# Kernel optimization log

Hardware: AMD Instinct MI355X
Metric: run time of the kernel (lower is better)

Reference implementation:

```python
import math
import jax, jax.numpy as jnp
from jax import lax

D_MODEL = 1024
BATCH = 8
SEQ = 2048
DEPTH = 4
DEC_BATCH = 128
DEC_SEQ = 8
PAST_LEN = 16384

SSD_HEAD_DIM = 64
SSD_HEADS = D_MODEL // SSD_HEAD_DIM
SSD_INNER = SSD_HEADS * SSD_HEAD_DIM
SSD_GROUPS = 2
SSD_STATE = 128
SSD_CONV = 4
SSD_CHUNK = 128
SSD_CONV_DIM = SSD_INNER + 2 * SSD_GROUPS * SSD_STATE
DT_MIN = 0.001
DT_MAX = 0.1
SGU_WIDTH = D_MODEL // 2
SGU_GROUPS = 4
SGU_CHUNK = 128
SGU_GW = SGU_WIDTH // SGU_GROUPS
POOL_WIDTH = D_MODEL // 2
POOL_WINDOWS = (2, 4, 8, 16)
POOL_GROUPS = len(POOL_WINDOWS)
POOL_GW = POOL_WIDTH // POOL_GROUPS
POOL_BUF = max(POOL_WINDOWS) - 1
D_FF = -(-8 * D_MODEL // (3 * 256)) * 256
PLE_DIM = 256
N_BRANCH = 3
EPS = 1e-6
O_Z = 0
O_XBC = O_Z + SSD_INNER
O_DT = O_XBC + SSD_CONV_DIM
O_UV = O_DT + SSD_HEADS
O_POOL = O_UV + 2 * SGU_WIDTH
O_GATE = O_POOL + POOL_WIDTH
IN_DIM = O_GATE + N_BRANCH * D_MODEL


def rmsnorm(x, g):
    xf = x.astype(jnp.float32)
    y = xf * lax.rsqrt(jnp.mean(xf * xf, axis=-1, keepdims=True) + EPS)
    return (y * g.astype(jnp.float32)).astype(x.dtype)


def segsum(a):
    cs = jnp.cumsum(a, axis=-1)
    diff = cs[..., :, None] - cs[..., None, :]
    T = a.shape[-1]
    mask = jnp.tril(jnp.ones((T, T), dtype=bool))
    return jnp.where(mask, diff, -jnp.inf)


def ssd_scan(xdt, da, b, c, h0):
    n, L, H, P = xdt.shape
    G, N = b.shape[2], b.shape[3]
    R = H // G
    Q = min(SSD_CHUNK, L)
    Lp = -(-L // Q) * Q
    pad = Lp - L
    if pad:
        pw = ((0, 0), (0, pad), (0, 0), (0, 0))
        xdt = jnp.pad(xdt, pw)
        b = jnp.pad(b, pw)
        c = jnp.pad(c, pw)
        da = jnp.pad(da, ((0, 0), (0, pad), (0, 0)))
    nc = Lp // Q
    X = xdt.reshape(n, nc, Q, G, R, P)
    A = da.reshape(n, nc, Q, G, R).transpose(0, 3, 4, 1, 2)
    Bc = b.reshape(n, nc, Q, G, N)
    Cc = c.reshape(n, nc, Q, G, N)
    A_cs = jnp.cumsum(A, axis=-1)
    Lmat = jnp.exp(segsum(A))
    CB = jnp.einsum('bclgn,bcsgn->bgcls', Cc, Bc)
    y_diag = jnp.einsum('bgrcls,bcsgrp->bclgrp', CB[:, :, None] * Lmat, X)
    decay_states = jnp.exp(A_cs[..., -1:] - A_cs)
    states = jnp.einsum('bclgn,bgrcl,bclgrp->bcgrpn', Bc, decay_states, X)
    states = jnp.concatenate([h0.reshape(n, 1, G, R, P, N), states], axis=1)
    chunk_tot = jnp.pad(A_cs[..., -1], ((0, 0), (0, 0), (0, 0), (1, 0)))
    decay_chunk = jnp.exp(segsum(chunk_tot))
    new_states = jnp.einsum('bgrzc,bcgrpn->bzgrpn', decay_chunk, states)
    prev_states, final = new_states[:, :-1], new_states[:, -1]
    y_off = jnp.einsum('bclgn,bcgrpn,bgrcl->bclgrp', Cc, prev_states, jnp.exp(A_cs))
    y = (y_diag + y_off).reshape(n, Lp, H, P)[:, :L]
    return y, final.reshape(n, H, P, N)


def ssd_branch(z, xbc, dt_raw, conv_buf, h0, conv_w, conv_b, dt_bias, a_log, d_skip, norm_g):
    n, L, _ = xbc.shape
    dtype = xbc.dtype
    f32 = jnp.float32
    xp = jnp.concatenate([conv_buf.astype(dtype), xbc], axis=1)
    new_conv = xp[:, -(SSD_CONV - 1):]
    acc = xp[:, 0:L] * conv_w[0]
    for k in range(1, SSD_CONV):
        acc = acc + xp[:, k:k + L] * conv_w[k]
    xbc_c = jax.nn.silu((acc + conv_b).astype(f32))
    xs = xbc_c[..., :SSD_INNER].reshape(n, L, SSD_HEADS, SSD_HEAD_DIM)
    bs = xbc_c[..., SSD_INNER:SSD_INNER + SSD_GROUPS * SSD_STATE].reshape(n, L, SSD_GROUPS, SSD_STATE)
    cs = xbc_c[..., SSD_INNER + SSD_GROUPS * SSD_STATE:].reshape(n, L, SSD_GROUPS, SSD_STATE)
    dt = jax.nn.softplus(dt_raw.astype(f32) + dt_bias.astype(f32))
    a = -jnp.exp(a_log.astype(f32))
    y, h_last = ssd_scan(xs * dt[..., None], dt * a, bs, cs, h0.astype(f32))
    y = y + d_skip.astype(f32)[:, None] * xs
    y = y.reshape(n, L, SSD_INNER) * jax.nn.silu(z.astype(f32))
    yg = y.reshape(n, L, SSD_GROUPS, SSD_INNER // SSD_GROUPS)
    yg = yg * lax.rsqrt(jnp.mean(yg * yg, axis=-1, keepdims=True) + EPS)
    y = yg.reshape(n, L, SSD_INNER) * norm_g.astype(f32)
    return y.astype(dtype), new_conv, h_last.astype(h0.dtype)


def sgu_branch(uv, ln_g, ln_b, w_sp, b_sp):
    n, L, _ = uv.shape
    dtype = uv.dtype
    f32 = jnp.float32
    a = jax.nn.gelu(uv.astype(f32))
    u, v = a[..., :SGU_WIDTH], a[..., SGU_WIDTH:]
    mu = jnp.mean(v, axis=-1, keepdims=True)
    var = jnp.mean(jnp.square(v - mu), axis=-1, keepdims=True)
    vn = (v - mu) * lax.rsqrt(var + EPS) * ln_g.astype(f32) + ln_b.astype(f32)
    Lp = -(-L // SGU_CHUNK) * SGU_CHUNK
    vp = jnp.pad(vn, ((0, 0), (0, Lp - L), (0, 0)))
    vc = vp.reshape(n, Lp // SGU_CHUNK, SGU_CHUNK, SGU_GROUPS, SGU_GW)
    wm = w_sp.astype(f32) * jnp.tril(jnp.ones((SGU_CHUNK, SGU_CHUNK), f32))
    s = jnp.einsum('gts,bcsgd->bctgd', wm, vc) + b_sp.astype(f32).T[None, None, :, :, None]
    s = s.reshape(n, Lp, SGU_WIDTH)[:, :L]
    return (u * s).astype(dtype), vn.astype(dtype)


def pool_branch(xc, buf, start, pool_w, pool_scale):
    n, L, C = xc.shape
    f32 = jnp.float32
    xf = xc.astype(f32)
    xp = jnp.concatenate([buf.astype(f32), xf], axis=1)
    new_buf = xp[:, -POOL_BUF:].astype(xc.dtype)
    cs = jnp.concatenate([jnp.zeros((n, 1, C), f32), jnp.cumsum(xp, axis=1)], axis=1)
    pos = start + jnp.arange(L)
    means = []
    for g, w in enumerate(POOL_WINDOWS):
        sl = slice(g * POOL_GW, (g + 1) * POOL_GW)
        hi = cs[:, POOL_BUF + 1:POOL_BUF + 1 + L, sl]
        lo = cs[:, POOL_BUF + 1 - w:POOL_BUF + 1 - w + L, sl]
        cnt = jnp.minimum(pos + 1, w).astype(f32)
        means.append((hi - lo) / cnt[None, :, None])
    pooled = jnp.concatenate(means, axis=-1)
    d = (pooled - xf).reshape(n, L, POOL_GROUPS, POOL_GW)
    y = jnp.einsum('blgc,gcd->blgd', d, pool_w.astype(f32)).reshape(n, L, C) * pool_scale.astype(f32)
    return y.astype(xc.dtype), new_buf


def trunk(x, p, conv_state, ssm_state, pool_state, start, W):
    (norm_mix, w_in, conv_w, conv_b, dt_bias, a_log, d_skip, ssd_norm, sgu_ln_g, sgu_ln_b,
     w_spatial, b_spatial, pool_w, pool_scale, w_br_a, w_br_b, w_br_c, w_out, norm_ffn,
     w_gate_up, w_down, norm_ple, w_ple_gate, w_ple_up, final_norm) = W
    n, L, _ = x.shape
    v_from = ((start + L - 1) // SGU_CHUNK) * SGU_CHUNK - start
    convs, ssms, pools, vrows = [], [], [], []
    for i in range(DEPTH):
        h = rmsnorm(x, norm_mix[i])
        proj = h @ w_in[i]
        ya, c_new, s_new = ssd_branch(proj[..., O_Z:O_XBC], proj[..., O_XBC:O_DT], proj[..., O_DT:O_UV],
                                      conv_state[i], ssm_state[i], conv_w[i], conv_b[i], dt_bias[i],
                                      a_log[i], d_skip[i], ssd_norm[i])
        yb, v_new = sgu_branch(proj[..., O_UV:O_POOL], sgu_ln_g[i], sgu_ln_b[i], w_spatial[i], b_spatial[i])
        yc, p_new = pool_branch(proj[..., O_POOL:O_GATE], pool_state[i], start, pool_w[i], pool_scale[i])
        g = jax.nn.sigmoid(proj[..., O_GATE:].astype(jnp.float32)).astype(x.dtype)
        merged = (g[..., :D_MODEL] * (ya @ w_br_a[i])
                  + g[..., D_MODEL:2 * D_MODEL] * (yb @ w_br_b[i])
                  + g[..., 2 * D_MODEL:] * (yc @ w_br_c[i]))
        x = x + merged @ w_out[i]
        h = rmsnorm(x, norm_ffn[i])
        gu = h @ w_gate_up[i]
        x = x + (jax.nn.silu(gu[..., :D_FF]) * gu[..., D_FF:]) @ w_down[i]
        h = rmsnorm(x, norm_ple[i])
        x = x + (p[i] @ w_ple_up[i]) * jax.nn.sigmoid(h @ w_ple_gate[i])
        convs.append(c_new)
        ssms.append(s_new)
        pools.append(p_new)
        vrows.append(v_new[:, v_from:])
    y = rmsnorm(x, final_norm)
    return y, jnp.stack(convs), jnp.stack(ssms), jnp.stack(pools), jnp.stack(vrows)


def setup_inputs(seed: int = 0) -> dict:
    key = jax.random.key(seed)
    keys = list(jax.random.split(key, 32))
    f32 = jnp.float32

    def nrm(k, shape, scale):
        return jax.random.normal(k, shape, f32) * scale

    x_prompt = nrm(keys[0], (BATCH, SEQ, D_MODEL), 1.0)
    x_sample = nrm(keys[1], (DEC_BATCH, DEC_SEQ, D_MODEL), 1.0)
    state_conv = nrm(keys[2], (DEPTH, DEC_BATCH, SSD_CONV - 1, SSD_CONV_DIM), 1.0)
    state_ssm = nrm(keys[3], (DEPTH, DEC_BATCH, SSD_HEADS, SSD_HEAD_DIM, SSD_STATE), 0.3)
    state_pool = nrm(keys[4], (DEPTH, DEC_BATCH, POOL_BUF, POOL_WIDTH), 1.0)
    p_prompt = nrm(keys[5], (DEPTH, BATCH, SEQ, PLE_DIM), 1.0)
    p_sample = nrm(keys[6], (DEPTH, DEC_BATCH, DEC_SEQ, PLE_DIM), 1.0)
    norm_mix = 1.0 + nrm(keys[7], (DEPTH, D_MODEL), 0.02)
    w_in = nrm(keys[8], (DEPTH, D_MODEL, IN_DIM), D_MODEL ** -0.5)
    conv_w = nrm(keys[9], (DEPTH, SSD_CONV, SSD_CONV_DIM), SSD_CONV ** -0.5)
    conv_b = nrm(keys[10], (DEPTH, SSD_CONV_DIM), 0.02)
    dt0 = jnp.exp(jax.random.uniform(keys[11], (DEPTH, SSD_HEADS), f32, math.log(DT_MIN), math.log(DT_MAX)))
    dt_bias = dt0 + jnp.log(-jnp.expm1(-dt0))
    a_log = jnp.log(jax.random.uniform(keys[12], (DEPTH, SSD_HEADS), f32, 1.0, 16.0))
    d_skip = 1.0 + nrm(keys[13], (DEPTH, SSD_HEADS), 0.02)
    ssd_norm = 1.0 + nrm(keys[14], (DEPTH, SSD_INNER), 0.02)
    sgu_ln_g = 1.0 + nrm(keys[15], (DEPTH, SGU_WIDTH), 0.02)
    sgu_ln_b = nrm(keys[16], (DEPTH, SGU_WIDTH), 0.02)
    w_spatial = nrm(keys[17], (DEPTH, SGU_GROUPS, SGU_CHUNK, SGU_CHUNK), SGU_CHUNK ** -0.5)
# ... rest of the reference not shown
```

## Files before the change

### kernel.hip

```cpp
#include <hip/hip_runtime.h>
#include <hip/hip_cooperative_groups.h>
#include <cstdio>
namespace cg = cooperative_groups;

#define LAS __attribute__((address_space(3)))
typedef unsigned short bf16_t;
typedef unsigned char uchar;
typedef short bf16x8 __attribute__((ext_vector_type(8)));
typedef float f32x4 __attribute__((ext_vector_type(4)));
typedef unsigned u32x4 __attribute__((ext_vector_type(4)));
typedef unsigned u32x2 __attribute__((ext_vector_type(2)));

#ifndef MULTI_LAUNCH
#define MULTI_LAUNCH 0
#endif

constexpr int MT = 17408, MPR = 16384, DM = 1024, NPROJ = 7168, NIN = 7424, DFF = 2816;
constexpr float EPS = 1e-6f;
constexpr int NTHR = 512;
constexpr int LDS_BYTES = 143360;
constexpr int C_Z = 0, C_XBC = 1024, C_U = 2560, C_V = 3072, C_POOL = 3584, C_GA = 4096, C_GB = 5120, C_GC = 6144;
constexpr size_t al256(size_t x) { return (x + 255) & ~(size_t)255; }
constexpr size_t WS_WIN = 0;
constexpr size_t WS_WBR = WS_WIN + (size_t)4 * NIN * 1024 * 2;
constexpr size_t WS_WOUT = WS_WBR + (size_t)4 * 1024 * 2048 * 2;
constexpr size_t WS_WGU = WS_WOUT + (size_t)4 * 1024 * 1024 * 2;
constexpr size_t WS_WDN = WS_WGU + (size_t)4 * 5632 * 1024 * 2;
constexpr size_t WS_WPG = WS_WDN + (size_t)4 * 1024 * 2816 * 2;
constexpr size_t WS_WPU = WS_WPG + (size_t)4 * 1024 * 1024 * 2;
constexpr size_t WS_X = WS_WPU + (size_t)4 * 1024 * 256 * 2;
constexpr size_t WS_XN = WS_X + (size_t)MT * 1024 * 4;
constexpr size_t WS_RSS = WS_XN + (size_t)MT * 1024 * 2;
constexpr size_t WS_PROJ = al256(WS_RSS + (size_t)13 * MT * 16 * 4);
constexpr size_t WS_DT = WS_PROJ + (size_t)MT * NPROJ * 2;
constexpr size_t WS_Y = WS_DT + (size_t)MT * 16 * 4;
constexpr size_t WS_SSQ = WS_Y + (size_t)MT * 2048 * 2;
constexpr size_t WS_MRG = WS_SSQ + (size_t)MT * 16 * 4;
constexpr size_t WS_ACT = WS_MRG + (size_t)MT * 1024 * 2;
constexpr size_t WS_UP = WS_ACT + (size_t)MT * DFF * 2;
constexpr size_t WS_PBF = WS_UP + (size_t)4 * MT * 1024 * 2;
constexpr size_t WS_XN2 = WS_PBF + (size_t)4 * MT * 256 * 2;
constexpr size_t WS_BAR = WS_XN2 + (size_t)MT * 1024 * 2;
constexpr size_t WS_CBC = WS_BAR + 16384;
constexpr size_t WS_END = WS_CBC + (size_t)MPR * 512 * 2;
constexpr size_t O_Y = 0;
constexpr size_t O_CONVP = (size_t)MT * 1024;
constexpr size_t O_SSMP = O_CONVP + (size_t)4 * 8 * 3 * 1536;
constexpr size_t O_POOLP = O_SSMP + (size_t)4 * 8 * 16 * 64 * 128;
constexpr size_t O_VP = O_POOLP + (size_t)4 * 8 * 15 * 512;
constexpr size_t O_CONVS = O_VP + (size_t)4 * 8 * 128 * 512;
constexpr size_t O_SSMS = O_CONVS + (size_t)4 * 128 * 3 * 1536;
constexpr size_t O_POOLS = O_SSMS + (size_t)4 * 128 * 16 * 64 * 128;
constexpr size_t O_VS = O_POOLS + (size_t)4 * 128 * 15 * 512;
constexpr size_t O_END = O_VS + (size_t)4 * 128 * 8 * 512;

struct Params {
    const float* in[32];
    float* out;
    uchar* ws;
    int ph_lo, ph_hi;
};
enum { I_XP = 0, I_XS, I_SCONV, I_SSSM, I_SPOOL, I_PP, I_PS, I_NMIX, I_WIN, I_CONVW, I_CONVB, I_DTB, I_ALOG, I_DSKIP, I_SSDN, I_LNG, I_LNB, I_WSP, I_BSP,
       I_POOLW, I_POOLS, I_WBRA, I_WBRB, I_WBRC, I_WOUT, I_NFFN, I_WGU, I_WDN, I_NPLE, I_WPG, I_WPU, I_FN };


__device__ __forceinline__ int launder_s(int i) { asm volatile("" : "+s"(i)); return i; }
__device__ __forceinline__ int launder_v(int i) { asm volatile("" : "+v"(i)); return i; }
template <class T> __device__ __forceinline__ T* launder_p(T* p) { asm volatile("" : "+s"(p)); return p; }
__device__ __forceinline__ size_t launder_z() { size_t z = 0; asm volatile("" : "+s"(z)); return z; }
typedef const float __attribute__((address_space(1)))* gcf_t;
#define PIN(i) ((const float*)(gcf_t)(P.in[launder_s(i)]))
#define TIDX launder_v((int)threadIdx.x)
#define BIDX launder_s((int)blockIdx.x)
#define GDIM launder_s((int)gridDim.x)
__device__ __forceinline__ unsigned cvt_pk_bf16(float lo, float hi) { unsigned r; asm("v_cvt_pk_bf16_f32 %0, %1, %2" : "=v"(r) : "v"(lo), "v"(hi)); return r; }
__device__ __forceinline__ float bf_lo(unsigned w) { return __uint_as_float(w << 16); }
__device__ __forceinline__ float bf_hi(unsigned w) { return __uint_as_float(w & 0xffff0000u); }
__device__ __forceinline__ float bf1(bf16_t b) { return __uint_as_float(((unsigned)b) << 16); }
__device__ __forceinline__ float frcp(float x) { return __builtin_amdgcn_rcpf(x); }
__device__ __forceinline__ float sigmoidf_(float x) { return frcp(1.0f + __expf(-x)); }
__device__ __forceinline__ float siluf_(float x) { return x * sigmoidf_(x); }
__device__ __forceinline__ float gelu_tanh(float x) { const float u = 1.5957691216057308f * (x + 0.044715f * x * x * x); return x * sigmoidf_(u); }
__device__ __forceinline__ float softplusf_(float x) {
    const float e = __expf(-fabsf(x));
    const float l = e < 0.03f ? e * (1.0f - e * (0.5f - e * (0.33333334f - e * 0.25f))) : __logf(1.0f + e);
    return fmaxf(x, 0.f) + l;
}
__device__ __forceinline__ float shx(float v, int m) { return __shfl_xor(v, m, 64); }

__device__ __forceinline__ float rownorm(const float* rssp, int row) {
    const f32x4 a = *(const f32x4*)(rssp + (size_t)row * 16), b = *(const f32x4*)(rssp + (size_t)row * 16 + 4), c = *(const f32x4*)(rssp + (size_t)row * 16 + 8), d = *(const f32x4*)(rssp + (size_t)row * 16 + 12);
    const float s = ((a[0] + a[1]) + (a[2] + a[3])) + ((b[0] + b[1]) + (b[2] + b[3])) + ((c[0] + c[1]) + (c[2] + c[3])) + ((d[0] + d[1]) + (d[2] + d[3]));
    return rsqrtf(s * (1.0f / 1024.0f) + EPS);
}
constexpr int BM = 256, BK = 64, HALF = 128, HTB = HALF * BK * 2, NXCD = 8, WGM = 8;
__device__ __forceinline__ int lds_byte(int r, int c) { const int st = (r >> 4) * 2 + (c >> 5), rr = r & 15, cc = c & 31, ob = rr * 64 + cc * 2; return st * 1024 + (ob ^ (((ob >> 9) & 1) << 5)); }
__device__ __forceinline__ void stage_rc(int b, int& R, int& C) { const int st = b / 1024, sb = b % 1024, swz = sb ^ (((sb >> 9) & 1) << 5); R = (st >> 1) * 16 + swz / 64; C = (st & 1) * 32 + (swz % 64) / 2; }

struct Unit { int pm, pn, seg, lay; };
enum { EPI_UP = 0, EPI_P1, EPI_P3, EPI_P4, EPI_P5, EPI_P6, EPI_P7 };

struct GPh {
    const bf16_t* A; const bf16_t* Bt; int lda, ldb, K, nM, nN, nseg, nlay; size_t a_lay, b_lay;
    int G, c;
    const float* rss; float* rss_next; const bf16_t* XS; bf16_t* XD; bf16_t* O; float* DT; const bf16_t* PROJ; const float* SSQ; const bf16_t* UPB;
    __device__ __forceinline__ bool next(int i, Unit& u) const {
        const int tiles = nM * nN; const long L = (long)(i / nseg) * G + c; if (L >= (long)tiles * nlay) return false;
        u.seg = i % nseg; u.lay = (int)(L / tiles); int wgid = (int)(L % tiles);
        { const int q = tiles / NXCD, r = tiles % NXCD, xcd = wgid % NXCD, off = wgid / NXCD; wgid = (xcd < r ? xcd * (q + 1) : r * (q + 1) + (xcd - r) * q) + off; }
        const int nig = WGM * nN, gid = wgid / nig, fm = gid * WGM, gsz = (nM - fm) < WGM ? (nM - fm) : WGM;
        u.pm = fm + ((wgid % nig) % gsz); u.pn = (wgid % nig) / gsz; return true;
    }
    __device__ __forceinline__ const char* pa(const Unit& u) const { return (const char*)(A + u.lay * a_lay + (size_t)u.pm * BM * lda + (size_t)u.seg * K); }
    __device__ __forceinline__ const char* pb(const Unit& u) const { return (const char*)(Bt + u.lay * b_lay + (size_t)u.pn * BM * ldb + (size_t)u.seg * K); }
};

__device__ __forceinline__ void p3_rowscale(const GPh& P, const int row, const int seg, float& rs0, float& rs1) {
    rs0 = 1.f; rs1 = 1.f;
    if (seg < 2) { const f32x4 a0 = *(const f32x4*)(P.SSQ + (size_t)row * 16), a1 = *(const f32x4*)(P.SSQ + (size_t)row * 16 + 4), b0 = *(const f32x4*)(P.SSQ + (size_t)row * 16 + 8), b1 = *(const f32x4*)(P.SSQ + (size_t)row * 16 + 12);
        rs0 = rsqrtf((a0[0] + a0[1] + a0[2] + a0[3] + a1[0] + a1[1] + a1[2] + a1[3]) * (1.0f / 512.0f) + EPS);
        rs1 = rsqrtf((b0[0] + b0[1] + b0[2] + b0[3] + b1[0] + b1[1] + b1[2] + b1[3]) * (1.0f / 512.0f) + EPS); }
}
__device__ __forceinline__ void p3_elem(const GPh& P, f32x4& v, const int row, const int col, const int seg, const float rs0, const float rs1) {
    const bf16_t* prow = P.PROJ + (size_t)row * NPROJ;
    if (seg == 0) { v = v * (rs0 * frcp(rs1)); }
    else if (seg == 1) { const u32x2 ga = *(const u32x2*)(prow + C_GA + col), gb = *(const u32x2*)(prow + C_GB + col);
        v[0] *= rs1 * bf_lo(ga.x) * frcp(bf_lo(gb.x)); v[1] *= rs1 * bf_hi(ga.x) * frcp(bf_hi(gb.x)); v[2] *= rs1 * bf_lo(ga.y) * frcp(bf_lo(gb.y)); v[3] *= rs1 * bf_hi(ga.y) * frcp(bf_hi(gb.y)); }
    else if (seg == 2) { const u32x2 ga = *(const u32x2*)(prow + C_GB + col), gb = *(const u32x2*)(prow + C_GC + col);
        v[0] *= bf_lo(ga.x) * frcp(bf_lo(gb.x)); v[1] *= bf_hi(ga.x) * frcp(bf_hi(gb.x)); v[2] *= bf_lo(ga.y) * frcp(bf_lo(gb.y)); v[3] *= bf_hi(ga.y) * frcp(bf_hi(gb.y)); }
    else { const u32x2 gc = *(const u32x2*)(prow + C_GC + col);
        u32x2 o; o.x = cvt_pk_bf16(v[0] * bf_lo(gc.x), v[1] * bf_hi(gc.x)); o.y = cvt_pk_bf16(v[2] * bf_lo(gc.y), v[3] * bf_hi(gc.y)); *(u32x2*)(P.O + (size_t)row * 1024 + col) = o; }
}
template <int EPI>
__device__ __forceinline__ void epi_row(const GPh& P, f32x4 (&a)[2][2], const int row, const int col0, const int pn, const int wc, const int fq, const int seg, const int lay) {
    if constexpr (EPI == EPI_UP) {
        bf16_t* O = P.O + (size_t)lay * MT * 1024;
#pragma unroll
        for (int bj = 0; bj < 2; ++bj)
#pragma unroll
            for (int n = 0; n < 2; ++n) { const int col = col0 + bj * HALF + n * 16; const f32x4 v = a[bj][n];
                u32x2 o; o.x = cvt_pk_bf16(v[0], v[1]); o.y = cvt_pk_bf16(v[2], v[3]); *(u32x2*)(O + (size_t)row * 1024 + col) = o; }
    } else if constexpr (EPI == EPI_P1) {
        const float r = rownorm(P.rss, row);
#pragma unroll
        for (int bj = 0; bj < 2; ++bj)
#pragma unroll
            for (int n = 0; n < 2; ++n) { const int col = col0 + bj * HALF + n * 16; f32x4 v = a[bj][n] * r;
                if (pn == 28) { if (col - NPROJ < 16) *(f32x4*)(P.DT + (size_t)row * 16 + (col - NPROJ)) = v; }
                else {
                    if (pn >= 10 && pn < 14) { v[0] = gelu_tanh(v[0]); v[1] = gelu_tanh(v[1]); v[2] = gelu_tanh(v[2]); v[3] = gelu_tanh(v[3]); }
                    else if (pn >= 16) { v[0] = sigmoidf_(v[0]); v[1] = sigmoidf_(v[1]); v[2] = sigmoidf_(v[2]); v[3] = sigmoidf_(v[3]); }
                    u32x2 o; o.x = cvt_pk_bf16(v[0], v[1]); o.y = cvt_pk_bf16(v[2], v[3]); *(u32x2*)(P.O + (size_t)row * NPROJ + col) = o; } }
    } else if constexpr (EPI == EPI_P3) {
        float rs0, rs1; p3_rowscale(P, row, seg, rs0, rs1);
#pragma unroll
        for (int bj = 0; bj < 2; ++bj)
#pragma unroll
            for (int n = 0; n < 2; ++n) p3_elem(P, a[bj][n], row, col0 + bj * HALF + n * 16, seg, rs0, rs1);
    } else if constexpr (EPI == EPI_P5) {
        const float r = rownorm(P.rss, row);
#pragma unroll
        for (int bj = 0; bj < 2; ++bj) { const f32x4 g = a[bj][0] * r, uu = a[bj][1] * r;
            const int ocol = 16 * (8 * pn + 4 * bj + wc) + 4 * fq;
            u32x2 o; o.x = cvt_pk_bf16(siluf_(g[0]) * uu[0], siluf_(g[1]) * uu[1]); o.y = cvt_pk_bf16(siluf_(g[2]) * uu[2], siluf_(g[3]) * uu[3]);
            *(u32x2*)(P.O + (size_t)row * DFF + ocol) = o; }
    } else {
        float ss = 0.f; float r7 = 0.f;
        if constexpr (EPI == EPI_P7) r7 = rownorm(P.rss, row);
#pragma unroll
        for (int bj = 0; bj < 2; ++bj)
#pragma unroll
            for (int n = 0; n < 2; ++n) { const int col = col0 + bj * HALF + n * 16; const f32x4 v = a[bj][n];
                const u32x2 xo = *(const u32x2*)(P.XS + (size_t)row * 1024 + col);
                f32x4 xv = (f32x4){bf_lo(xo.x), bf_hi(xo.x), bf_lo(xo.y), bf_hi(xo.y)};
                if constexpr (EPI == EPI_P7) { const u32x2 up = *(const u32x2*)(P.UPB + (size_t)row * 1024 + col);
                    xv[0] += bf_lo(up.x) * sigmoidf_(v[0] * r7); xv[1] += bf_hi(up.x) * sigmoidf_(v[1] * r7); xv[2] += bf_lo(up.y) * sigmoidf_(v[2] * r7); xv[3] += bf_hi(up.y) * sigmoidf_(v[3] * r7); }
                else xv += v;
                u32x2 o; o.x = cvt_pk_bf16(xv[0], xv[1]); o.y = cvt_pk_bf16(xv[2], xv[3]); *(u32x2*)(P.XD + (size_t)row * 1024 + col) = o;
                const float q0 = bf_lo(o.x), q1 = bf_hi(o.x), q2 = bf_lo(o.y), q3 = bf_hi(o.y);
                ss += q0 * q0 + q1 * q1 + q2 * q2 + q3 * q3; }
        ss += shx(ss, 16); ss += shx(ss, 32);
        if (fq == 0) P.rss_next[(size_t)row * 16 + pn * 4 + wc] = ss;
    }
}
template <int EPI>
__device__ __forceinline__ void epilogue(const GPh& P, f32x4 (&acc)[2][2][4][2], const Unit& u, int, int, int, int) {
    const int tid_ = TIDX, wid_ = tid_ >> 6, wr = wid_ >> 2, wc = wid_ & 3, fr = tid_ & 15, fq = (tid_ >> 4) & 3;
    const int row0 = u.pm * BM + wr * 64 + fr, col0 = u.pn * BM + wc * 32 + 4 * fq;
#pragma unroll
    for (int ai = 0; ai < 2; ++ai)
#pragma unroll
        for (int m = 0; m < 4; ++m) {
            const int row = row0 + ai * HALF + m * 16;
            if constexpr (EPI == EPI_P3) {
                float rs0, rs1; p3_rowscale(P, row, u.seg, rs0, rs1);
#pragma unroll
                for (int bj = 0; bj < 2; ++bj)
#pragma unroll
                    for (int n = 0; n < 2; ++n) p3_elem(P, acc[ai][bj][m][n], row, col0 + bj * HALF + n * 16, u.seg, rs0, rs1);
            } else {
                f32x4 a[2][2] = {{acc[ai][0][m][0], acc[ai][0][m][1]}, {acc[ai][1][m][0], acc[ai][1][m][1]}};
                epi_row<EPI>(P, a, row, col0, u.pn, wc, fq, u.seg, u.lay);
            }
        }
}

template <int EPI>
__device__ __forceinline__ void mini_gemm(LAS uchar* lds, const GPh& P) {
    const int tid = TIDX, wid = tid >> 6, lane = tid & 63, kh = wid >> 2, wc = wid & 3, fr = lane & 15, fq = lane >> 4;
    const int nseg = P.nseg, K = P.K, Kh = K >> 1;
    for (int su = P.c; su < 256; su += P.G) {
        const int strip = su >> 2, pn = su & 3; const int row = MPR + strip * 16 + fr;
        const bf16_t* Ap = P.A + (size_t)row * P.lda + fq * 8;
        const bf16_t* Bp = P.Bt + (size_t)(pn * 256 + wc * 32 + fr) * P.ldb + fq * 8;
        f32x4 a[2][2];
#pragma unroll
        for (int bj = 0; bj < 2; ++bj)
#pragma unroll
            for (int n = 0; n < 2; ++n) a[bj][n] = (f32x4){0.f, 0.f, 0.f, 0.f};
        __syncthreads();
        for (int seg = 0; seg < nseg; ++seg) {
            const int kbeg = seg * K + kh * Kh;
#pragma unroll 1
            for (int k0 = kbeg; k0 < kbeg + Kh; k0 += 128) {
                bf16x8 af[4], bfr[4][2][2];
#pragma unroll
                for (int s = 0; s < 4; ++s) { af[s] = *(const bf16x8*)(Ap + k0 + s * 32);
#pragma unroll
                    for (int bj = 0; bj < 2; ++bj)
#pragma unroll
                        for (int n = 0; n < 2; ++n) bfr[s][bj][n] = *(const bf16x8*)(Bp + (size_t)(bj * HALF + n * 16) * P.ldb + k0 + s * 32); }
#pragma unroll
                for (int s = 0; s < 4; ++s)
#pragma unroll
                    for (int bj = 0; bj < 2; ++bj)
#pragma unroll
                        for (int n = 0; n < 2; ++n) a[bj][n] = __builtin_amdgcn_mfma_f32_16x16x32_bf16(bfr[s][bj][n], af[s], a[bj][n], 0, 0, 0);
            }
            if (EPI == EPI_P3 && seg < 3) epi_row<EPI>(P, a, row, pn * 256 + wc * 32 + 4 * fq, pn, wc, fq, seg, 0);
        }
        LAS f32x4* xch = (LAS f32x4*)lds;
        if (kh == 1) {
#pragma unroll
            for (int bj = 0; bj < 2; ++bj)
#pragma unroll
                for (int n = 0; n < 2; ++n) xch[((wc * 4 + bj * 2 + n) * 64) + lane] = a[bj][n];
        }
        __syncthreads();
        if (kh == 0) {
#pragma unroll
            for (int bj = 0; bj < 2; ++bj)
#pragma unroll
                for (int n = 0; n < 2; ++n) a[bj][n] += xch[((wc * 4 + bj * 2 + n) * 64) + lane];
            epi_row<EPI>(P, a, row, pn * 256 + wc * 32 + 4 * fq, pn, wc, fq, nseg - 1, 0);
        }
    }
}

template <int EPI>
__device__ __forceinline__ void gemm_phase(LAS uchar* lds, const GPh& P) {
    const int tid = TIDX, wid = __builtin_amdgcn_readfirstlane(tid >> 6), lane = tid & 63, wr = wid >> 2, wc = wid & 3, fr = lane & 15, fq = lane >> 4;
    const int K = P.K, nt = K / BK;
    unsigned voffA[2], voffB[2];
#pragma unroll
    for (int i = 0; i < 2; ++i) { int R, C; stage_rc(tid * 16 + i * 8192, R, C); voffA[i] = (unsigned)(R * P.lda + C) * 2u; voffB[i] = (unsigned)(R * P.ldb + C) * 2u; }
    const size_t kstep = (size_t)(BK * 2);
    const size_t hstepA = (size_t)HALF * P.lda * 2, hstepB = (size_t)HALF * P.ldb * 2;
    const unsigned ldsw = (unsigned)wid * 1024u;
    const int aoff = lds_byte(wr * 64 + fr, fq * 8), boff = lds_byte(wc * 32 + fr, fq * 8);
#define PG8_SA(b, h) (((b) * 2 + (h)) * HTB)
#define PG8_SB(b, h) ((4 + (b) * 2 + (h)) * HTB)
#define PG8_STAGE(bufoff, gbase, voff) do { _Pragma("unroll") for (int _i = 0; _i < 2; ++_i) \
        __builtin_amdgcn_global_load_lds((const unsigned*)((const char*)(gbase) + (voff)[_i]), (LAS unsigned*)(lds + (bufoff) + ldsw + _i * 8192), 16, 0, 0); } while (0)
#define PG8_LDA(dst, b, h) do { _Pragma("unroll") for (int m = 0; m < 4; ++m) _Pragma("unroll") for (int k = 0; k < 2; ++k) dst[m][k] = *(const LAS bf16x8*)(lds + PG8_SA(b, h) + aoff + m * 2048 + k * 1024); } while (0)
#define PG8_LDB(dst, b, h) do { _Pragma("unroll") for (int n = 0; n < 2; ++n) _Pragma("unroll") for (int k = 0; k < 2; ++k) dst[n][k] = *(const LAS bf16x8*)(lds + PG8_SB(b, h) + boff + n * 2048 + k * 1024); } while (0)
#define PG8_MMA(ai, bj, At, Bt) do { __builtin_amdgcn_s_setprio(1); _Pragma("unroll") for (int m = 0; m < 4; ++m) _Pragma("unroll") for (int n = 0; n < 2; ++n) _Pragma("unroll") for (int k = 0; k < 2; ++k) \
        acc[ai][bj][m][n] = __builtin_amdgcn_mfma_f32_16x16x32_bf16(Bt[n][k], At[m][k], acc[ai][bj][m][n], 0, 0, 0); __builtin_amdgcn_s_setprio(0); } while (0)
#define PG8_WAIT_V(n) asm volatile("s_waitcnt vmcnt(" #n ")" ::: "memory")
#define PG8_WAIT_L(n) asm volatile("s_waitcnt lgkmcnt(" #n ")" ::: "memory")
#define PG8_BAR __builtin_amdgcn_s_barrier()
#define PG8_SCHED __builtin_amdgcn_sched_barrier(0)
    Unit cur, nxt; int ui = 0;
    if (!P.next(0, cur)) return;
    f32x4 acc[2][2][4][2];
#pragma unroll
    for (int a = 0; a < 2; ++a)
#pragma unroll
        for (int b = 0; b < 2; ++b)
#pragma unroll
            for (int m = 0; m < 4; ++m)
#pragma unroll
                for (int n = 0; n < 2; ++n) acc[a][b][m][n] = (f32x4){0.f, 0.f, 0.f, 0.f};
    bf16x8 At[4][2], B0[2][2], B1[2][2];
    const char* cA = P.pa(cur); const char* cB = P.pb(cur);
    PG8_STAGE(PG8_SB(0, 0), cB, voffB); PG8_STAGE(PG8_SA(0, 0), cA, voffA); PG8_STAGE(PG8_SB(0, 1), cB + hstepB, voffB); PG8_STAGE(PG8_SA(0, 1), cA + hstepA, voffA);
    if (wr == 1) PG8_BAR;
    PG8_WAIT_V(4); PG8_BAR;
    PG8_STAGE(PG8_SB(1, 0), cB + kstep, voffB); PG8_STAGE(PG8_SA(1, 0), cA + kstep, voffA); PG8_STAGE(PG8_SB(1, 1), cB + hstepB + kstep, voffB);
    PG8_WAIT_V(6); PG8_BAR;
    for (;;) {
        const bool has_next = P.next(ui + 1, nxt);
        const char* nA = has_next ? P.pa(nxt) : cA; const char* nB = has_next ? P.pb(nxt) : cB;
        for (int t = 0; t < nt; t += 2) {
            const bool last = (t == nt - 2);
            const char* a1 = cA + (size_t)(t + 1) * kstep;
            const char* a2 = last ? nA : cA + (size_t)(t + 2) * kstep; const char* b2 = last ? nB : cB + (size_t)(t + 2) * kstep;
            const char* a3 = a2 + kstep; const char* b3 = b2 + kstep;
// ... 161 lines not shown
    for (int i = 0; i < 4; ++i) S[i] = (f32x4){0.f, 0.f, 0.f, 0.f};
    const int wu = __builtin_amdgcn_readfirstlane(w);
    const bf16_t* xsrc = PROJ + (size_t)(b * 2048) * NPROJ + C_XBC;
    const float* cwp = PIN(I_CONVW) + (size_t)l * 4 * 1536; const float* cbp = PIN(I_CONVB) + (size_t)l * 1536;
    const bf16_t* CBC = (const bf16_t*)((P.ws + launder_z()) + WS_CBC);
    float dN0 = 0.f, dN1 = 0.f;
#define SSD_LD1(cc, i, dst) do { if ((i) == 0) { const int ch_ = h * 64 + wu * 8; \
            _Pragma("unroll") for (int k = 0; k < 5; ++k) { const int pos = (cc) * 128 + 2 * lane - 3 + k; \
                dst[k] = (u32x4){0u, 0u, 0u, 0u}; if (pos >= 0) dst[k] = *(const u32x4*)(xsrc + (size_t)pos * NPROJ + ch_); } } \
        else { const int cgx_ = 8 * (i) + wu; const int col_ = cgx_ < 24 ? g * 128 + (cgx_ - 8) * 8 : 256 + g * 128 + (cgx_ - 24) * 8; \
            const bf16_t* cs_ = CBC + ((size_t)b * 2048 + (cc) * 128 + 2 * lane) * 512 + col_; dst[0] = *(const u32x4*)cs_; dst[1] = *(const u32x4*)(cs_ + 512); } } while (0)
#define SSD_DTLOAD(cc) do { if (w == 0) { dN0 = DT[(size_t)(b * 2048 + (cc) * 128 + 2 * lane) * 16 + h]; dN1 = DT[(size_t)(b * 2048 + (cc) * 128 + 2 * lane + 1) * 16 + h]; } } while (0)
#define SSD_SCAL(sb) do { if (w == 0) { LAS float* acs_ = (LAS float*)(lds + L_SC + (sb) * 2048); \
            const float d0 = softplusf_(dN0 + dtb), d1 = softplusf_(dN1 + dtb); const float a0 = d0 * a_h, a1 = d1 * a_h; float inc = a0 + a1; \
            _Pragma("unroll") for (int s = 1; s < 64; s <<= 1) { const float o = __shfl_up(inc, s, 64); if (lane >= s) inc += o; } \
            const float tot = __shfl(inc, 63, 64); const float c1 = inc, c0 = inc - a1; \
            acs_[2 * lane] = c0; acs_[2 * lane + 1] = c1; acs_[128 + 2 * lane] = d0; acs_[128 + 2 * lane + 1] = d1; \
            acs_[256 + 2 * lane] = __expf(c0); acs_[256 + 2 * lane + 1] = __expf(c1); acs_[384 + 2 * lane] = __expf(tot - c0) * d0; acs_[384 + 2 * lane + 1] = __expf(tot - c1) * d1; } } while (0)
#define SSD_CONV(sb, cc) do { const int lr = 2 * launder_v(lane); const LAS float* decdt_ = (const LAS float*)(lds + L_SC + (sb) * 2048) + 384; \
        u32x4 xr[2][5]; SSD_LD1(cc, 0, xr[0]); \
        _Pragma("unroll") for (int i = 0; i < 5; ++i) { const int cgx = 8 * i + wu; const int ch_ = xbc_chan(cgx * 8, h, g); \
            if (i < 4) SSD_LD1(cc, i + 1, xr[(i + 1) & 1]); \
            float xf[5][8]; \
            _Pragma("unroll") for (int k = 0; k < (i == 0 ? 5 : 2); ++k) { const u32x4 v = xr[i & 1][k]; \
                xf[k][0] = bf_lo(v.x); xf[k][1] = bf_hi(v.x); xf[k][2] = bf_lo(v.y); xf[k][3] = bf_hi(v.y); xf[k][4] = bf_lo(v.z); xf[k][5] = bf_hi(v.z); xf[k][6] = bf_lo(v.w); xf[k][7] = bf_hi(v.w); } \
            float o0[8], o1[8]; \
            if (i == 0) { _Pragma("unroll") for (int j = 0; j < 8; ++j) { \
                const float w0 = cwp[ch_ + j], w1 = cwp[1536 + ch_ + j], w2 = cwp[3072 + ch_ + j], w3 = cwp[4608 + ch_ + j]; \
                const float bb = cbp[ch_ + j]; \
                o0[j] = siluf_(bb + w0 * xf[0][j] + w1 * xf[1][j] + w2 * xf[2][j] + w3 * xf[3][j]); \
                o1[j] = siluf_(bb + w0 * xf[1][j] + w1 * xf[2][j] + w2 * xf[3][j] + w3 * xf[4][j]); } } \
            else { _Pragma("unroll") for (int j = 0; j < 8; ++j) { o0[j] = xf[0][j]; o1[j] = xf[1][j]; } } \
            if (cgx < 8) { _Pragma("unroll") for (int j = 0; j < 8; ++j) *(LAS unsigned*)(lds + L_XT + (cgx * 8 + j) * PB + lr * 2) = cvt_pk_bf16(o0[j], o1[j]); } \
            else if (cgx < 24) { const int n0 = (cgx - 8) * 8; const float s0 = decdt_[lr], s1 = decdt_[lr + 1]; \
                u32x4 q; q.x = cvt_pk_bf16(o0[0], o0[1]); q.y = cvt_pk_bf16(o0[2], o0[3]); q.z = cvt_pk_bf16(o0[4], o0[5]); q.w = cvt_pk_bf16(o0[6], o0[7]); *(LAS u32x4*)(lds + L_BS + lr * PB + n0 * 2) = q; \
                q.x = cvt_pk_bf16(o1[0], o1[1]); q.y = cvt_pk_bf16(o1[2], o1[3]); q.z = cvt_pk_bf16(o1[4], o1[5]); q.w = cvt_pk_bf16(o1[6], o1[7]); *(LAS u32x4*)(lds + L_BS + (lr + 1) * PB + n0 * 2) = q; \
                _Pragma("unroll") for (int j = 0; j < 8; ++j) *(LAS unsigned*)(lds + L_BDT + (n0 + j) * PB + lr * 2) = cvt_pk_bf16(o0[j] * s0, o1[j] * s1); } \
            else { const int n0 = (cgx - 24) * 8; \
                u32x4 q; q.x = cvt_pk_bf16(o0[0], o0[1]); q.y = cvt_pk_bf16(o0[2], o0[3]); q.z = cvt_pk_bf16(o0[4], o0[5]); q.w = cvt_pk_bf16(o0[6], o0[7]); *(LAS u32x4*)(lds + L_CS + lr * PB + n0 * 2) = q; \
                q.x = cvt_pk_bf16(o1[0], o1[1]); q.y = cvt_pk_bf16(o1[2], o1[3]); q.z = cvt_pk_bf16(o1[4], o1[5]); q.w = cvt_pk_bf16(o1[6], o1[7]); *(LAS u32x4*)(lds + L_CS + (lr + 1) * PB + n0 * 2) = q; } } } while (0)

    __syncthreads();
    SSD_DTLOAD(0);
    SSD_SCAL(0);
    __syncthreads();
    SSD_CONV(0, 0);
#pragma unroll 1
    for (int c = 0; c < 16; ++c) {
        const int grow0 = b * 2048 + c * 128, sb = c & 1;
        LAS float* acs = (LAS float*)(lds + L_SC + sb * 2048); LAS float* dtv = acs + 128; LAS float* eacs = acs + 256;
        __syncthreads();
        if (c < 15) SSD_DTLOAD(c + 1);
        const int lrow = 16 * w + fr, row = grow0 + lrow;
        u32x2 zz[4];
#pragma unroll
        for (int ni = 0; ni < 4; ++ni) zz[ni] = *(const u32x2*)(PROJ + (size_t)row * NPROJ + C_Z + h * 64 + ni * 16 + 4 * fq);
        if (c < 15) SSD_SCAL(sb ^ 1);
        {
            f32x4 cb[8];
#pragma unroll
            for (int i = 0; i < 8; ++i) cb[i] = (f32x4){0.f, 0.f, 0.f, 0.f};
            wmma<8, 4>(lds + L_CS + w * 16 * PB, lds + L_BS, PB, cb, fr, fq);
            __syncthreads();
            const float al = acs[lrow];
#pragma unroll
            for (int ni = 0; ni < 8; ++ni) { const int s0 = ni * 16 + 4 * fq; float mv[4];
#pragma unroll
                for (int e = 0; e < 4; ++e) { const int s = s0 + e; const float dd = fminf(al - acs[s], 0.f); mv[e] = (s <= lrow) ? cb[ni][e] * __expf(dd) * dtv[s] : 0.f; }
                u32x2 o; o.x = cvt_pk_bf16(mv[0], mv[1]); o.y = cvt_pk_bf16(mv[2], mv[3]); *(LAS u32x2*)(lds + L_BS + lrow * PB + s0 * 2) = o; }
        }
        __syncthreads();
        {
            f32x4 y[4];
#pragma unroll
            for (int i = 0; i < 4; ++i) y[i] = (f32x4){0.f, 0.f, 0.f, 0.f};
            if (c > 0) { wmma<4, 4>(lds + L_CS + w * 16 * PB, lds + L_SB, PB, y, fr, fq); const float ea = eacs[lrow];
#pragma unroll
                for (int i = 0; i < 4; ++i) y[i] = y[i] * ea; }
            wmma<4, 4>(lds + L_BS + w * 16 * PB, lds + L_XT, PB, y, fr, fq);
            float ssq = 0.f;
#pragma unroll
            for (int ni = 0; ni < 4; ++ni) { const int p0 = ni * 16 + 4 * fq;
                const f32x4 ng = *(const f32x4*)(PIN(I_SSDN) + (size_t)l * 1024 + h * 64 + p0);
                float zf[4] = {bf_lo(zz[ni].x), bf_hi(zz[ni].x), bf_lo(zz[ni].y), bf_hi(zz[ni].y)}; float ov[4];
#pragma unroll
                for (int e = 0; e < 4; ++e) { const float xs = bf1(*(const LAS bf16_t*)(lds + L_XT + (p0 + e) * PB + lrow * 2)); const float v = (y[ni][e] + Dh * xs) * siluf_(zf[e]); ssq += v * v; ov[e] = v * ng[e]; }
                u32x2 o; o.x = cvt_pk_bf16(ov[0], ov[1]); o.y = cvt_pk_bf16(ov[2], ov[3]); *(u32x2*)(Y + (size_t)row * 2048 + h * 64 + p0) = o; }
            ssq += shx(ssq, 16); ssq += shx(ssq, 32);
            if (fq == 0) SSQ[(size_t)row * 16 + h] = ssq;
        }
        __syncthreads();
        {
            const float et = eacs[127];
#pragma unroll
            for (int i = 0; i < 4; ++i) S[i] = S[i] * et;
            wmma<4, 4>(lds + L_XT + (w >> 1) * 16 * PB, lds + L_BDT + (w & 1) * 64 * PB, PB, S, fr, fq);
            const int p = (w >> 1) * 16 + fr;
#pragma unroll
            for (int ni = 0; ni < 4; ++ni) { const int n0 = (w & 1) * 64 + ni * 16 + 4 * fq; u32x2 o; o.x = cvt_pk_bf16(S[ni][0], S[ni][1]); o.y = cvt_pk_bf16(S[ni][2], S[ni][3]); *(LAS u32x2*)(lds + L_SB + p * PB + n0 * 2) = o; }
        }
        __syncthreads();
        if (c < 15) SSD_CONV(sb ^ 1, c + 1);
    }
#undef SSD_LD1
#undef SSD_DTLOAD
#undef SSD_SCAL
#undef SSD_CONV
    {
        float* dst = (P.out + launder_z()) + O_SSMP + ((size_t)((l * 8 + b) * 16 + h) * 64) * 128; const int p = (w >> 1) * 16 + fr;
#pragma unroll
        for (int ni = 0; ni < 4; ++ni) { const int n0 = (w & 1) * 64 + ni * 16 + 4 * fq; *(f32x4*)(dst + (size_t)p * 128 + n0) = S[ni]; }
    }
}

__device__ __forceinline__ void ssd_sample(LAS uchar* lds, const Params& P, int l, int b, int hp) {
    const int tid = TIDX, half = tid >> 8, t8 = tid & 255, h = hp * 2 + half, g = h >> 3;
    const bf16_t* PROJ = (const bf16_t*)((P.ws + launder_z()) + WS_PROJ); const float* DT = (const float*)((P.ws + launder_z()) + WS_DT);
    bf16_t* Y = (bf16_t*)((P.ws + launder_z()) + WS_Y); float* SSQ = (float*)((P.ws + launder_z()) + WS_SSQ);
    LAS float* xs = (LAS float*)(lds + half * 16384); LAS float* Bv = xs + 512; LAS float* Cv = xs + 1536; LAS float* sdt = xs + 2560; LAS float* sdec = xs + 2568; LAS float* yv = xs + 2576;
    const int row0 = MPR + b * 8;
    const int l16 = t8 & 15, pr = t8 >> 4;
    const float* hin = PIN(I_SSSM) + ((size_t)((l * 128 + b) * 16 + h) * 64) * 128;
    f32x4 hs[4][2];
// ... 390 lines not shown
```

Measured before the change: 5.572 ms.

## Tile gate buffers, restructure decode GEMM mapping with prefetch, move z loads

Measured after the change: 5.566 ms. No clear change (-0.1%).

```diff
diff --git a/kernel.hip b/kernel.hip
--- a/kernel.hip
+++ b/kernel.hip
@@ -42,7 +42,8 @@
 constexpr size_t WS_XN2 = WS_PBF + (size_t)4 * MT * 256 * 2;
 constexpr size_t WS_BAR = WS_XN2 + (size_t)MT * 1024 * 2;
 constexpr size_t WS_CBC = WS_BAR + 16384;
-constexpr size_t WS_END = WS_CBC + (size_t)MPR * 512 * 2;
+constexpr size_t WS_GT2 = WS_CBC + (size_t)MPR * 512 * 2;
+constexpr size_t WS_END = WS_GT2 + (size_t)MT * 1024 * 2;
 constexpr size_t O_Y = 0;
 constexpr size_t O_CONVP = (size_t)MT * 1024;
 constexpr size_t O_SSMP = O_CONVP + (size_t)4 * 8 * 3 * 1536;
@@ -115,48 +116,55 @@
     __device__ __forceinline__ const char* pb(const Unit& u) const { return (const char*)(Bt + u.lay * b_lay + (size_t)u.pn * BM * ldb + (size_t)u.seg * K); }
 };
 
+__device__ __forceinline__ int gate_off(const int row, const int col) { return ((((row >> 8) << 2) + (col >> 8)) << 16) + ((row & 255) << 8) + (col & 255); }
+__device__ __forceinline__ bf16_t* gate_addr(const GPh& P, const int g, const int goff) {
+    uchar* pb = (uchar*)P.PROJ;
+    bf16_t* base = (bf16_t*)(g < 2 ? pb + ((long)WS_X - (long)WS_PROJ) + (long)g * MT * 1024 * 2 : pb + ((long)WS_GT2 - (long)WS_PROJ));
+    return base + goff;
+}
 __device__ __forceinline__ void p3_rowscale(const GPh& P, const int row, const int seg, float& rs0, float& rs1) {
     rs0 = 1.f; rs1 = 1.f;
     if (seg < 2) { const f32x4 a0 = *(const f32x4*)(P.SSQ + (size_t)row * 16), a1 = *(const f32x4*)(P.SSQ + (size_t)row * 16 + 4), b0 = *(const f32x4*)(P.SSQ + (size_t)row * 16 + 8), b1 = *(const f32x4*)(P.SSQ + (size_t)row * 16 + 12);
         rs0 = rsqrtf((a0[0] + a0[1] + a0[2] + a0[3] + a1[0] + a1[1] + a1[2] + a1[3]) * (1.0f / 512.0f) + EPS);
         rs1 = rsqrtf((b0[0] + b0[1] + b0[2] + b0[3] + b1[0] + b1[1] + b1[2] + b1[3]) * (1.0f / 512.0f) + EPS); }
 }
-__device__ __forceinline__ void p3_elem(const GPh& P, f32x4& v, const int row, const int col, const int seg, const float rs0, const float rs1) {
-    const bf16_t* prow = P.PROJ + (size_t)row * NPROJ;
+__device__ __forceinline__ void p3_elem(const GPh& P, f32x4& v, const int row, const int col, const int goff, const int seg, const float rs0, const float rs1) {
     if (seg == 0) { v = v * (rs0 * frcp(rs1)); }
-    else if (seg == 1) { const u32x2 ga = *(const u32x2*)(prow + C_GA + col), gb = *(const u32x2*)(prow + C_GB + col);
+    else if (seg == 1) { const u32x2 ga = *(const u32x2*)gate_addr(P, 0, goff), gb = *(const u32x2*)gate_addr(P, 1, goff);
         v[0] *= rs1 * bf_lo(ga.x) * frcp(bf_lo(gb.x)); v[1] *= rs1 * bf_hi(ga.x) * frcp(bf_hi(gb.x)); v[2] *= rs1 * bf_lo(ga.y) * frcp(bf_lo(gb.y)); v[3] *= rs1 * bf_hi(ga.y) * frcp(bf_hi(gb.y)); }
-    else if (seg == 2) { const u32x2 ga = *(const u32x2*)(prow + C_GB + col), gb = *(const u32x2*)(prow + C_GC + col);
+    else if (seg == 2) { const u32x2 ga = *(const u32x2*)gate_addr(P, 1, goff), gb = *(const u32x2*)gate_addr(P, 2, goff);
         v[0] *= bf_lo(ga.x) * frcp(bf_lo(gb.x)); v[1] *= bf_hi(ga.x) * frcp(bf_hi(gb.x)); v[2] *= bf_lo(ga.y) * frcp(bf_lo(gb.y)); v[3] *= bf_hi(ga.y) * frcp(bf_hi(gb.y)); }
-    else { const u32x2 gc = *(const u32x2*)(prow + C_GC + col);
+    else { const u32x2 gc = *(const u32x2*)gate_addr(P, 2, goff);
         u32x2 o; o.x = cvt_pk_bf16(v[0] * bf_lo(gc.x), v[1] * bf_hi(gc.x)); o.y = cvt_pk_bf16(v[2] * bf_lo(gc.y), v[3] * bf_hi(gc.y)); *(u32x2*)(P.O + (size_t)row * 1024 + col) = o; }
 }
 template <int EPI>
-__device__ __forceinline__ void epi_row(const GPh& P, f32x4 (&a)[2][2], const int row, const int col0, const int pn, const int wc, const int fq, const int seg, const int lay) {
+__device__ __forceinline__ void epi_row(const GPh& P, f32x4 (&a)[2][2], const int row, const int col0, const int pn, const int wc, const int fq, const int seg, const int lay, const int bjs = HALF, const int pidx = -1) {
     if constexpr (EPI == EPI_UP) {
         bf16_t* O = P.O + (size_t)lay * MT * 1024;
 #pragma unroll
         for (int bj = 0; bj < 2; ++bj)
 #pragma unroll
-            for (int n = 0; n < 2; ++n) { const int col = col0 + bj * HALF + n * 16; const f32x4 v = a[bj][n];
-                u32x2 o; o.x = cvt_pk_bf16(v[0], v[1]); o.y = cvt_pk_bf16(v[2], v[3]); *(u32x2*)(O + (size_t)row * 1024 + col) = o; }
+            for (int n = 0; n < 2; ++n) { const int col = col0 + bj * bjs + n * 16; const f32x4 v = a[bj][n];
+                u32x2 o; o.x = cvt_pk_bf16(v[0], v[1]); o.y = cvt_pk_bf16(v[2], v[3]); *(u32x2*)(O + gate_off(row, col)) = o; }
     } else if constexpr (EPI == EPI_P1) {
         const float r = rownorm(P.rss, row);
 #pragma unroll
         for (int bj = 0; bj < 2; ++bj)
 #pragma unroll
-            for (int n = 0; n < 2; ++n) { const int col = col0 + bj * HALF + n * 16; f32x4 v = a[bj][n] * r;
+            for (int n = 0; n < 2; ++n) { const int col = col0 + bj * bjs + n * 16; f32x4 v = a[bj][n] * r;
                 if (pn == 28) { if (col - NPROJ < 16) *(f32x4*)(P.DT + (size_t)row * 16 + (col - NPROJ)) = v; }
                 else {
                     if (pn >= 10 && pn < 14) { v[0] = gelu_tanh(v[0]); v[1] = gelu_tanh(v[1]); v[2] = gelu_tanh(v[2]); v[3] = gelu_tanh(v[3]); }
-                    else if (pn >= 16) { v[0] = sigmoidf_(v[0]); v[1] = sigmoidf_(v[1]); v[2] = sigmoidf_(v[2]); v[3] = sigmoidf_(v[3]); }
-                    u32x2 o; o.x = cvt_pk_bf16(v[0], v[1]); o.y = cvt_pk_bf16(v[2], v[3]); *(u32x2*)(P.O + (size_t)row * NPROJ + col) = o; } }
+                    u32x2 o;
+                    if (pn >= 16) { v[0] = sigmoidf_(v[0]); v[1] = sigmoidf_(v[1]); v[2] = sigmoidf_(v[2]); v[3] = sigmoidf_(v[3]);
+                        o.x = cvt_pk_bf16(v[0], v[1]); o.y = cvt_pk_bf16(v[2], v[3]); const int gcol = col - C_GA; *(u32x2*)gate_addr(P, gcol >> 10, gate_off(row, gcol & 1023)) = o; }
+                    else { o.x = cvt_pk_bf16(v[0], v[1]); o.y = cvt_pk_bf16(v[2], v[3]); *(u32x2*)(P.O + (size_t)row * NPROJ + col) = o; } } }
     } else if constexpr (EPI == EPI_P3) {
         float rs0, rs1; p3_rowscale(P, row, seg, rs0, rs1);
 #pragma unroll
         for (int bj = 0; bj < 2; ++bj)
 #pragma unroll
-            for (int n = 0; n < 2; ++n) p3_elem(P, a[bj][n], row, col0 + bj * HALF + n * 16, seg, rs0, rs1);
+            for (int n = 0; n < 2; ++n) p3_elem(P, a[bj][n], row, col0 + bj * bjs + n * 16, gate_off(row, col0 + bj * bjs + n * 16), seg, rs0, rs1);
     } else if constexpr (EPI == EPI_P5) {
         const float r = rownorm(P.rss, row);
 #pragma unroll
@@ -170,17 +178,17 @@
 #pragma unroll
         for (int bj = 0; bj < 2; ++bj)
 #pragma unroll
-            for (int n = 0; n < 2; ++n) { const int col = col0 + bj * HALF + n * 16; const f32x4 v = a[bj][n];
+            for (int n = 0; n < 2; ++n) { const int col = col0 + bj * bjs + n * 16; const f32x4 v = a[bj][n];
                 const u32x2 xo = *(const u32x2*)(P.XS + (size_t)row * 1024 + col);
                 f32x4 xv = (f32x4){bf_lo(xo.x), bf_hi(xo.x), bf_lo(xo.y), bf_hi(xo.y)};
-                if constexpr (EPI == EPI_P7) { const u32x2 up = *(const u32x2*)(P.UPB + (size_t)row * 1024 + col);
+                if constexpr (EPI == EPI_P7) { const u32x2 up = *(const u32x2*)(P.UPB + gate_off(row, col));
                     xv[0] += bf_lo(up.x) * sigmoidf_(v[0] * r7); xv[1] += bf_hi(up.x) * sigmoidf_(v[1] * r7); xv[2] += bf_lo(up.y) * sigmoidf_(v[2] * r7); xv[3] += bf_hi(up.y) * sigmoidf_(v[3] * r7); }
                 else xv += v;
                 u32x2 o; o.x = cvt_pk_bf16(xv[0], xv[1]); o.y = cvt_pk_bf16(xv[2], xv[3]); *(u32x2*)(P.XD + (size_t)row * 1024 + col) = o;
                 const float q0 = bf_lo(o.x), q1 = bf_hi(o.x), q2 = bf_lo(o.y), q3 = bf_hi(o.y);
                 ss += q0 * q0 + q1 * q1 + q2 * q2 + q3 * q3; }
         ss += shx(ss, 16); ss += shx(ss, 32);
-        if (fq == 0) P.rss_next[(size_t)row * 16 + pn * 4 + wc] = ss;
+        if (fq == 0) P.rss_next[(size_t)row * 16 + (pidx >= 0 ? pidx : pn * 4 + wc)] = ss;
     }
 }
 template <int EPI>
@@ -194,10 +202,11 @@
             const int row = row0 + ai * HALF + m * 16;
             if constexpr (EPI == EPI_P3) {
                 float rs0, rs1; p3_rowscale(P, row, u.seg, rs0, rs1);
+                const int grow = (((u.pm << 2) + u.pn) << 16) + ((row & 255) << 8) + (col0 & 255);
 #pragma unroll
                 for (int bj = 0; bj < 2; ++bj)
 #pragma unroll
-                    for (int n = 0; n < 2; ++n) p3_elem(P, acc[ai][bj][m][n], row, col0 + bj * HALF + n * 16, u.seg, rs0, rs1);
+                    for (int n = 0; n < 2; ++n) p3_elem(P, acc[ai][bj][m][n], row, col0 + bj * HALF + n * 16, grow + bj * HALF + n * 16, u.seg, rs0, rs1);
             } else {
                 f32x4 a[2][2] = {{acc[ai][0][m][0], acc[ai][0][m][1]}, {acc[ai][1][m][0], acc[ai][1][m][1]}};
                 epi_row<EPI>(P, a, row, col0, u.pn, wc, fq, u.seg, u.lay);
@@ -210,9 +219,9 @@
     const int tid = TIDX, wid = tid >> 6, lane = tid & 63, kh = wid >> 2, wc = wid & 3, fr = lane & 15, fq = lane >> 4;
     const int nseg = P.nseg, K = P.K, Kh = K >> 1;
     for (int su = P.c; su < 256; su += P.G) {
-        const int strip = su >> 2, pn = su & 3; const int row = MPR + strip * 16 + fr;
+        const int rg = su >> 4, cgp = su & 15; const int row = MPR + rg * 64 + wc * 16 + fr;
         const bf16_t* Ap = P.A + (size_t)row * P.lda + fq * 8;
-        const bf16_t* Bp = P.Bt + (size_t)(pn * 256 + wc * 32 + fr) * P.ldb + fq * 8;
+        const bf16_t* Bp = P.Bt + (size_t)(cgp * 64 + fr) * P.ldb + fq * 8;
         f32x4 a[2][2];
 #pragma unroll
         for (int bj = 0; bj < 2; ++bj)
@@ -220,24 +229,22 @@
             for (int n = 0; n < 2; ++n) a[bj][n] = (f32x4){0.f, 0.f, 0.f, 0.f};
         __syncthreads();
         for (int seg = 0; seg < nseg; ++seg) {
-            const int kbeg = seg * K + kh * Kh;
+            const int kbeg = seg * K + kh * Kh, kend = kbeg + Kh;
+            bf16x8 af[4], bfr[4][2][2];
+#define MG_LOAD(s, kk) do { af[s] = *(const bf16x8*)(Ap + (kk)); \
+                _Pragma("unroll") for (int bj = 0; bj < 2; ++bj) _Pragma("unroll") for (int n = 0; n < 2; ++n) bfr[s][bj][n] = *(const bf16x8*)(Bp + (size_t)(bj * 32 + n * 16) * P.ldb + (kk)); } while (0)
+#define MG_MMA(s) do { _Pragma("unroll") for (int bj = 0; bj < 2; ++bj) _Pragma("unroll") for (int n = 0; n < 2; ++n) \
+                a[bj][n] = __builtin_amdgcn_mfma_f32_16x16x32_bf16(bfr[s][bj][n], af[s], a[bj][n], 0, 0, 0); } while (0)
+#pragma unroll
+            for (int s = 0; s < 4; ++s) MG_LOAD(s, kbeg + 32 * s);
 #pragma unroll 1
-            for (int k0 = kbeg; k0 < kbeg + Kh; k0 += 128) {
-                bf16x8 af[4], bfr[4][2][2];
-#pragma unroll
-                for (int s = 0; s < 4; ++s) { af[s] = *(const bf16x8*)(Ap + k0 + s * 32);
-#pragma unroll
-                    for (int bj = 0; bj < 2; ++bj)
-#pragma unroll
-                        for (int n = 0; n < 2; ++n) bfr[s][bj][n] = *(const bf16x8*)(Bp + (size_t)(bj * HALF + n * 16) * P.ldb + k0 + s * 32); }
-#pragma unroll
-                for (int s = 0; s < 4; ++s)
-#pragma unroll
-                    for (int bj = 0; bj < 2; ++bj)
-#pragma unroll
-                        for (int n = 0; n < 2; ++n) a[bj][n] = __builtin_amdgcn_mfma_f32_16x16x32_bf16(bfr[s][bj][n], af[s], a[bj][n], 0, 0, 0);
+            for (int k0 = kbeg; k0 < kend; k0 += 128) {
+#pragma unroll
+                for (int s = 0; s < 4; ++s) { MG_MMA(s); if (k0 + 128 + 32 * s < kend) MG_LOAD(s, k0 + 128 + 32 * s); }
             }
-            if (EPI == EPI_P3 && seg < 3) epi_row<EPI>(P, a, row, pn * 256 + wc * 32 + 4 * fq, pn, wc, fq, seg, 0);
+#undef MG_LOAD
+#undef MG_MMA
+            if (EPI == EPI_P3 && seg < 3) epi_row<EPI>(P, a, row, cgp * 64 + 4 * fq, 0, wc, fq, seg, 0, 32, cgp);
         }
         LAS f32x4* xch = (LAS f32x4*)lds;
         if (kh == 1) {
@@ -252,7 +259,7 @@
             for (int bj = 0; bj < 2; ++bj)
 #pragma unroll
                 for (int n = 0; n < 2; ++n) a[bj][n] += xch[((wc * 4 + bj * 2 + n) * 64) + lane];
-            epi_row<EPI>(P, a, row, pn * 256 + wc * 32 + 4 * fq, pn, wc, fq, nseg - 1, 0);
+            epi_row<EPI>(P, a, row, cgp * 64 + 4 * fq, 0, wc, fq, nseg - 1, 0, 32, cgp);
         }
     }
 }
@@ -520,9 +527,6 @@
         __syncthreads();
         if (c < 15) SSD_DTLOAD(c + 1);
         const int lrow = 16 * w + fr, row = grow0 + lrow;
-        u32x2 zz[4];
-#pragma unroll
-        for (int ni = 0; ni < 4; ++ni) zz[ni] = *(const u32x2*)(PROJ + (size_t)row * NPROJ + C_Z + h * 64 + ni * 16 + 4 * fq);
         if (c < 15) SSD_SCAL(sb ^ 1);
         {
             f32x4 cb[8];
@@ -535,8 +539,12 @@
             for (int ni = 0; ni < 8; ++ni) { const int s0 = ni * 16 + 4 * fq; float mv[4];
 #pragma unroll
                 for (int e = 0; e < 4; ++e) { const int s = s0 + e; const float dd = fminf(al - acs[s], 0.f); mv[e] = (s <= lrow) ? cb[ni][e] * __expf(dd) * dtv[s] : 0.f; }
-                u32x2 o; o.x = cvt_pk_bf16(mv[0], mv[1]); o.y = cvt_pk_bf16(mv[2], mv[3]); *(LAS u32x2*)(lds + L_BS + lrow * PB + s0 * 2) = o; }
-        }
+                u32x2 o; o.x = cvt_pk_bf16(mv[0], mv[1]); o.y = cvt_pk_bf16(mv[2], mv[3]); *(LAS u32x2*)(lds + L_BS + lrow * PB + s0 * 2) = o;
+                if (ni & 1) __builtin_amdgcn_sched_barrier(0); }
+        }
+        u32x2 zz[4];
+#pragma unroll
+        for (int ni = 0; ni < 4; ++ni) zz[ni] = *(const u32x2*)(PROJ + (size_t)row * NPROJ + C_Z + h * 64 + ni * 16 + 4 * fq);
         __syncthreads();
         {
             f32x4 y[4];
```
